# Kernel tuning notes

Hardware: AMD Instinct MI355X
Metric: run time of the kernel (lower is better)

## Reference

```python
"""Two-layer hybrid decoder trunk (interleaved token mixers, post-norm DeepNorm, adaLN conditioning).

Layer i uses token mixer (i mod 2): 0 -> forgetting attention (FoX), 1 -> sliding-window GQA with
learned attention sinks and partial rotary. Every token mixer is followed by a gated ConvFFN channel
mixer. Every sub-layer is x <- LayerNorm(alpha * x + (1 + gate) * F(x * (1 + scale) + shift)), where
(shift, scale, gate) come from the per-sequence conditioning vector c.

Inputs:  x (BATCH, SEQ, D_MODEL) f32, c (BATCH, D_MODEL) f32, positions (BATCH, SEQ) int32, weights.
Output:  (BATCH, SEQ, D_MODEL).
"""
import jax, jax.numpy as jnp
from jax import lax

D_MODEL = 2048
BATCH = 8
SEQ = 2048
DEPTH = 2

N_MIXERS = 2
N_FOX = (DEPTH + 1) // 2
N_SWA = DEPTH // 2
Q_BLOCK = 128

FOX_HEADS = 16
FOX_HEAD_DIM = D_MODEL // FOX_HEADS
FOX_WIDTH = FOX_HEADS * FOX_HEAD_DIM

SWA_HEAD_DIM = 64
SWA_Q_HEADS = D_MODEL // SWA_HEAD_DIM
SWA_KV_HEADS = SWA_Q_HEADS // 8
SWA_GROUP = SWA_Q_HEADS // SWA_KV_HEADS
SWA_WINDOW = 128
ROPE_THETA = 500000.0
ROPE_DIM = SWA_HEAD_DIM // 4

D_FF = 5632
CONV_WIDTH = 3

DEEPNORM_ALPHA = (2.0 * DEPTH) ** 0.25
DEEPNORM_BETA = (8.0 * DEPTH) ** -0.25
LN_EPS = 1e-5
ADA_SCALE = 0.2
MAX_POS_OFFSET = 4096


def layer_norm(x, g, b):
    xf = x.astype(jnp.float32)
    mu = jnp.mean(xf, axis=-1, keepdims=True)
    var = jnp.mean(jnp.square(xf - mu), axis=-1, keepdims=True)
    y = (xf - mu) * lax.rsqrt(var + LN_EPS)
    return (y * g.astype(jnp.float32) + b.astype(jnp.float32)).astype(x.dtype)


def rope_partial(t, pos):
    inv_freq = ROPE_THETA ** (-jnp.arange(0, ROPE_DIM, 2, dtype=jnp.float32) / ROPE_DIM)
    ang = pos.astype(jnp.float32)[..., None] * inv_freq
    cos = jnp.cos(ang)[:, :, None, :]
    sin = jnp.sin(ang)[:, :, None, :]
    tr = t[..., :ROPE_DIM].astype(jnp.float32)
    t1, t2 = tr[..., :ROPE_DIM // 2], tr[..., ROPE_DIM // 2:]
    rot = jnp.concatenate([t1 * cos - t2 * sin, t2 * cos + t1 * sin], axis=-1)
    return jnp.concatenate([rot.astype(t.dtype), t[..., ROPE_DIM:]], axis=-1)


def fox_attention(h, w_in, b_f, w_o):
    """Forgetting attention: softmax(q k^T / sqrt(d) + C_t - C_s) v, C = cumsum log sigmoid(forget logits)."""
    B, S, _ = h.shape
    H, dh = FOX_HEADS, FOX_HEAD_DIM
    proj = h @ w_in
    q = proj[..., :FOX_WIDTH].reshape(B, S, H, dh)
    k = proj[..., FOX_WIDTH:2 * FOX_WIDTH].reshape(B, S, H, dh)
    v = proj[..., 2 * FOX_WIDTH:3 * FOX_WIDTH].reshape(B, S, H, dh)
    f_logit = proj[..., 3 * FOX_WIDTH:] + b_f
    log_f = jax.nn.log_sigmoid(f_logit.astype(jnp.float32))
    cum = jnp.cumsum(log_f, axis=1).transpose(0, 2, 1)
    nb = S // Q_BLOCK
    q_blocks = q.reshape(B, nb, Q_BLOCK, H, dh).transpose(1, 0, 2, 3, 4)
    cq_blocks = cum.reshape(B, H, nb, Q_BLOCK).transpose(2, 0, 1, 3)
    key_pos = jnp.arange(S)
    scale = FOX_HEAD_DIM ** -0.5

    def one_block(args):
        qb, cqb, bi = args
        s = jnp.einsum('bqhd,bkhd->bhqk', qb, k).astype(jnp.float32) * scale
        s = s + cqb[..., None] - cum[:, :, None, :]
        q_pos = bi * Q_BLOCK + jnp.arange(Q_BLOCK)
        causal = key_pos[None, :] <= q_pos[:, None]
        s = jnp.where(causal, s, -jnp.inf)
        p = jax.nn.softmax(s, axis=-1).astype(v.dtype)
        return jnp.einsum('bhqk,bkhd->bqhd', p, v)

    o = lax.map(one_block, (q_blocks, cq_blocks, jnp.arange(nb)))
    o = o.transpose(1, 0, 2, 3, 4).reshape(B, S, FOX_WIDTH)
    return o @ w_o


def swa_attention(h, pos, w_in, sinks, w_o):
    """Causal sliding-window GQA (window 128) with per-head sink logits, banded 128-blocks."""
    B, S, _ = h.shape
    Hq, Hk, G, dh = SWA_Q_HEADS, SWA_KV_HEADS, SWA_GROUP, SWA_HEAD_DIM
    proj = h @ w_in
    q = proj[..., :Hq * dh].reshape(B, S, Hq, dh)
    k = proj[..., Hq * dh:(Hq + Hk) * dh].reshape(B, S, Hk, dh)
    v = proj[..., (Hq + Hk) * dh:].reshape(B, S, Hk, dh)
    q = rope_partial(q, pos)
    k = rope_partial(k, pos)
    nb = S // Q_BLOCK
    qb = q.reshape(B, nb, Q_BLOCK, Hk, G, dh)

    def band(t):
        tb = t.reshape(B, nb, Q_BLOCK, Hk, dh)
        prev = jnp.concatenate([jnp.zeros_like(tb[:, :1]), tb[:, :-1]], axis=1)
        return jnp.concatenate([prev, tb], axis=2)

    kb, vb = band(k), band(v)
    s = jnp.einsum('bnqhgd,bnkhd->bnhgqk', qb, kb).astype(jnp.float32) * (dh ** -0.5)
    qi = jnp.arange(Q_BLOCK)[:, None]
    kj = jnp.arange(2 * Q_BLOCK)[None, :]
    rel = qi + Q_BLOCK - kj
    key_abs = (jnp.arange(nb) * Q_BLOCK)[:, None] - Q_BLOCK + kj
    mask = (rel >= 0)[None] & (rel < SWA_WINDOW)[None] & (key_abs[:, None, :] >= 0)
    s = jnp.where(mask[None, :, None, None], s, -jnp.inf)
    sink = jnp.broadcast_to(sinks.astype(jnp.float32).reshape(1, 1, Hk, G, 1, 1), s.shape[:-1] + (1,))
    p = jax.nn.softmax(jnp.concatenate([s, sink], axis=-1), axis=-1)[..., :-1].astype(v.dtype)
    o = jnp.einsum('bnhgqk,bnkhd->bnqhgd', p, vb).reshape(B, S, Hq * dh)
    return o @ w_o


def conv_ffn(h, w_up, conv_w, conv_b, w_down):
    """Gated MLP with causal depthwise conv (width 3) between up-projection and SiLU gate."""
    S = h.shape[1]
    u = h @ w_up
    up = jnp.pad(u, ((0, 0), (CONV_WIDTH - 1, 0), (0, 0)))
    u = sum(up[:, j:j + S] * conv_w[j] for j in range(CONV_WIDTH)) + conv_b
    g, val = u[..., :D_FF], u[..., D_FF:]
    return (jax.nn.silu(g) * val) @ w_down


def setup_inputs(seed: int = 0) -> dict:
    key = jax.random.key(seed)
    ks = jax.random.split(key, 20)
    f32 = jnp.float32
    n = lambda k, shape, s: (jax.random.normal(k, shape, f32) * s)
    D = D_MODEL
    x = n(ks[0], (BATCH, SEQ, D), 1.0)
    c = n(ks[1], (BATCH, D), 1.0)
    offset = jax.random.randint(ks[2], (BATCH, 1), 0, MAX_POS_OFFSET, dtype=jnp.int32)
    positions = (offset + jnp.arange(SEQ, dtype=jnp.int32)[None, :]).astype(jnp.int32)
    fox_w_in = n(ks[3], (N_FOX, D, 3 * FOX_WIDTH + FOX_HEADS), D ** -0.5)
    fox_b_f = n(ks[4], (N_FOX, FOX_HEADS), 0.1)
    fox_w_o = n(ks[5], (N_FOX, FOX_WIDTH, D), FOX_WIDTH ** -0.5 * DEEPNORM_BETA)
    swa_w_in = n(ks[6], (N_SWA, D, (SWA_Q_HEADS + 2 * SWA_KV_HEADS) * SWA_HEAD_DIM), D ** -0.5)
    swa_sinks = n(ks[7], (N_SWA, SWA_Q_HEADS), 0.5)
    swa_w_o = n(ks[8], (N_SWA, SWA_Q_HEADS * SWA_HEAD_DIM, D), (SWA_Q_HEADS * SWA_HEAD_DIM) ** -0.5 * DEEPNORM_BETA)
    ada_w = n(ks[9], (DEPTH, D, 6 * D), ADA_SCALE * D ** -0.5)
    ada_b = n(ks[10], (DEPTH, 6 * D), 0.02)
    ffn_w_up = n(ks[11], (DEPTH, D, 2 * D_FF), D ** -0.5)
    ffn_conv_w = n(ks[12], (DEPTH, CONV_WIDTH, 2 * D_FF), CONV_WIDTH ** -0.5)
    ffn_conv_b = n(ks[13], (DEPTH, 2 * D_FF), 0.02)
    ffn_w_down = n(ks[14], (DEPTH, D_FF, D), D_FF ** -0.5 * DEEPNORM_BETA)
    ln_mix_g = 1.0 + n(ks[15], (DEPTH, D), 0.02)
    ln_mix_b = n(ks[16], (DEPTH, D), 0.02)
    ln_ffn_g = 1.0 + n(ks[17], (DEPTH, D), 0.02)
    ln_ffn_b = n(ks[18], (DEPTH, D), 0.02)
    return {"x": x, "c": c, "positions": positions,
            "fox_w_in": fox_w_in, "fox_b_f": fox_b_f, "fox_w_o": fox_w_o,
            "swa_w_in": swa_w_in, "swa_sinks": swa_sinks, "swa_w_o": swa_w_o,
            "ada_w": ada_w, "ada_b": ada_b,
            "ffn_w_up": ffn_w_up, "ffn_conv_w": ffn_conv_w, "ffn_conv_b": ffn_conv_b, "ffn_w_down": ffn_w_down,
            "ln_mix_g": ln_mix_g, "ln_mix_b": ln_mix_b, "ln_ffn_g": ln_ffn_g, "ln_ffn_b": ln_ffn_b}


def reference(x, c, positions, fox_w_in, fox_b_f, fox_w_o, swa_w_in, swa_sinks, swa_w_o,
              ada_w, ada_b, ffn_w_up, ffn_conv_w, ffn_conv_b, ffn_w_down,
              ln_mix_g, ln_mix_b, ln_ffn_g, ln_ffn_b):
    c_act = jax.nn.silu(c)
    for i in range(DEPTH):
        mod = c_act @ ada_w[i] + ada_b[i]
        sh1, sc1, g1, sh2, sc2, g2 = jnp.split(mod[:, None, :], 6, axis=-1)
        h = x * (1.0 + sc1) + sh1
        j = i // N_MIXERS
        if i % N_MIXERS == 0:
            y = fox_attention(h, fox_w_in[j], fox_b_f[j], fox_w_o[j])
        else:
            y = swa_attention(h, positions, swa_w_in[j], swa_sinks[j], swa_w_o[j])
        x = layer_norm(DEEPNORM_ALPHA * x + (1.0 + g1) * y, ln_mix_g[i], ln_mix_b[i])
        h = x * (1.0 + sc2) + sh2
        y = conv_ffn(h, ffn_w_up[i], ffn_conv_w[i], ffn_conv_b[i], ffn_w_down[i])
        x = layer_norm(DEEPNORM_ALPHA * x + (1.0 + g2) * y, ln_ffn_g[i], ln_ffn_b[i])
    return x
```

## Files before the change

kernel.hip:

```cpp
#include <hip/hip_runtime.h>
#include <hip/hip_cooperative_groups.h>
#include <cstdio>
#include <cstdint>
#include <cmath>
namespace cg = cooperative_groups;
__device__ __forceinline__ int opaque_tid() { int t = threadIdx.x; asm volatile("" : "+v"(t)); return t & 511; }
namespace pg8 {
#define PG8_LAS __attribute__((address_space(3)))
typedef unsigned short bf16_t;
typedef short bf16x8 __attribute__((ext_vector_type(8)));
typedef float f32x4 __attribute__((ext_vector_type(4)));
typedef unsigned u32x4 __attribute__((ext_vector_type(4)));
typedef unsigned u32x2 __attribute__((ext_vector_type(2)));
constexpr int BM = 256, BK = 64, HALF = 128, HTB = HALF * BK * 2  , STAGE_BYTES = 8 * HTB, NXCD = 8, WGM = 8;

__host__ __device__ __forceinline__ int lds_byte(int r, int c) { const int st = (r >> 4) * 2 + (c >> 5), rr = r & 15, cc = c & 31, ob = rr * 64 + cc * 2; return st * 1024 + (ob ^ (((ob >> 9) & 1) << 5)); }
__host__ __device__ __forceinline__ void stage_rc(int b, int& R, int& C) { const int st = b / 1024, sb = b % 1024, swz = sb ^ (((sb >> 9) & 1) << 5); R = (st >> 1) * 16 + swz / 64; C = (st & 1) * 32 + (swz % 64) / 2; }
__host__ __device__ __forceinline__ int perm32(int rho) { const int n = rho >> 4, i = rho & 15; return 8 * (i >> 2) + 4 * n + (i & 3); }

struct Unit { int pm, pn; };
struct Gemm { const bf16_t* A; const bf16_t* Bt; int M, N, K; };

struct StaticOrder {
    int nM, nN, nwg, G, c;
// ... 415 lines not shown
    for (int d0 = 0; d0 < 8; ++d0) S.qr[d0] = load8(qb_ + qoff + d0 * 16); }
    SBAR();
    finishSM(pA0, pA1, alA, l_reg, pa0, pa1, pa2, pa3); SBAR();
    pv_tile<0>(o, vb0, pa0, pa1, pa2, pa3);
    if (even) { MASKT(pB0, pB1, NT - 1); partialSM(pB0, pB1, m_reg, mnB, alB); __syncthreads(); RESC(alB);
        finishSM(pB0, pB1, alB, l_reg, pa0, pa1, pa2, pa3); SBAR(); pv_tile<1>(o, vb0, pa0, pa1, pa2, pa3); }
    SBAR(); SEAM_K0();
    if (hi == 0) li_l[r32] = l_reg; asm volatile("s_waitcnt lgkmcnt(0)" ::: "memory");
    float rli[16];
#pragma unroll
    for (int r = 0; r < 16; ++r) rli[r] = __builtin_amdgcn_rcpf(li_l[crow(r, hi)]);
    bf16* Ow = cur.O + (size_t)(wid * QBLK) * PITCH; const unsigned ooff = 4 * hi * PITCH + r32;
#pragma unroll
    for (int r = 0; r < 16; ++r) { const int orow = crow(r, hi);
#pragma unroll
        for (int d0 = 0; d0 < 4; ++d0) { const float v = o[d0][r] * rli[r];
            const float vn = __shfl_xor(v, 1);
            if ((r32 & 1) == 0) *(unsigned*)(Ow + ((r & 3) + 8 * (r >> 2)) * PITCH + d0 * 32 + ooff) = cvtpk(v, vn); } }
    __syncthreads();
#undef RESC
#undef KBASE
#undef MASKT
#undef SEAM_K0
#undef HALF_STEP
}
#undef ROW
#undef VMW
#undef VMWN
#undef SLOAD_H
#undef SWRITE_HK
#undef SWRITE_HV
#undef SWRITE_H
}
namespace swa {
typedef unsigned short bf16;
typedef short bf16x8 __attribute__((ext_vector_type(8)));
typedef short s16x4 __attribute__((ext_vector_type(4)));
typedef float f32x16 __attribute__((ext_vector_type(16)));
typedef float f32x4 __attribute__((ext_vector_type(4)));
typedef unsigned u32x4 __attribute__((ext_vector_type(4)));
#define SLAS __attribute__((address_space(3)))
using fox::cvtpk;
constexpr int QKVP = 2560, OP = 2048, KROW = 144;
constexpr int LDS_K = 0, LDS_V = 256 * KROW, LDS_WS = LDS_V + 256 * 64 * 2, LDS_BYTES = LDS_WS + 8 * 256;
__device__ __forceinline__ int v_st2(int k, int c) { const int kk = (k & ~0xC) | ((k & 4) << 1) | ((k & 8) >> 1); return ((kk >> 3) * 2 + (c >> 5)) * 512 + ((kk & 7) * 32 + (c & 31)) * 2; }
__device__ __forceinline__ float bf_lo(unsigned w) { return __uint_as_float(w << 16); }
__device__ __forceinline__ float bf_hi(unsigned w) { return __uint_as_float(w & 0xffff0000u); }
__device__ __forceinline__ u32x4 rope8(u32x4 own, u32x4 oth, const float* tab, bool second) {
    const f32x4 c0 = *(const f32x4*)(tab), c1 = *(const f32x4*)(tab + 4), s0 = *(const f32x4*)(tab + 8), s1 = *(const f32x4*)(tab + 12);
    const float sg = second ? 1.f : -1.f;
    float cs[8] = {c0[0], c0[1], c0[2], c0[3], c1[0], c1[1], c1[2], c1[3]}, sn[8] = {s0[0], s0[1], s0[2], s0[3], s1[0], s1[1], s1[2], s1[3]};
    u32x4 r;
#pragma unroll
    for (int i = 0; i < 4; ++i) { const float a0 = bf_lo(own[i]), a1 = bf_hi(own[i]), b0 = bf_lo(oth[i]), b1 = bf_hi(oth[i]);
        const float o0 = a0 * cs[2 * i] + sg * b0 * sn[2 * i], o1 = a1 * cs[2 * i + 1] + sg * b1 * sn[2 * i + 1];
        r[i] = fox::cvtpk(o0, o1); }
    return r;
}
__device__ __forceinline__ void unit(int b, int n, int hk, const bf16* QKV, bf16* O, const float* rope, const float* sinks, char* lds) {
    const int tid = opaque_tid(), wid = __builtin_amdgcn_readfirstlane(tid >> 6), lane = tid & 63, r32 = lane & 31, hi = lane >> 5;
    const bf16* base = QKV + (size_t)(b * 2048) * QKVP;
    SLAS char* l3 = (SLAS char*)lds;
#pragma unroll
    for (int i = 0; i < 4; ++i) { const int row = i * 64 + (tid >> 3), c = tid & 7, s = 128 * (n - 1) + row; const bool valid = s >= 0;
        u32x4 kv = {0u, 0u, 0u, 0u}, vv = {0u, 0u, 0u, 0u};
        if (valid) { kv = *(const u32x4*)(base + (size_t)s * QKVP + 2048 + hk * 64 + 8 * c); vv = *(const u32x4*)(base + (size_t)s * QKVP + 2304 + hk * 64 + 8 * c); }
        u32x4 ot; ot[0] = __shfl_xor(kv[0], 1); ot[1] = __shfl_xor(kv[1], 1); ot[2] = __shfl_xor(kv[2], 1); ot[3] = __shfl_xor(kv[3], 1);
        if (c < 2 && valid) kv = rope8(kv, ot, rope + (size_t)(b * 2048 + s) * 16, c == 1);
        *(SLAS u32x4*)(l3 + LDS_K + row * KROW + c * 16) = kv;
        *(SLAS u32x4*)(l3 + LDS_V + v_st2(row, 8 * c)) = vv; }
    __syncthreads();
    const int hq = hk * 8 + wid;
    const float sinkL = sinks[hq] * 1.4426950408889634f;
    constexpr float C2 = 0.125f * 1.4426950408889634f;
    const int vb0 = LDS_V + fox::v_rd_base(lane);
    SLAS float* li_l = (SLAS float*)(l3 + LDS_WS + wid * 256);
    for (int c4 = 0; c4 < 4; ++c4) {
        const int qrow = b * 2048 + 128 * n + 32 * c4 + r32;
        bf16x8 qr[4];
#pragma unroll
        for (int ks = 0; ks < 4; ++ks) qr[ks] = *(const bf16x8*)(base + (size_t)(128 * n + 32 * c4 + r32) * QKVP + hq * 64 + 16 * ks + 8 * hi);
        { u32x4 own = __builtin_bit_cast(u32x4, qr[0]); u32x4 ot; ot[0] = __shfl_xor(own[0], 32); ot[1] = __shfl_xor(own[1], 32); ot[2] = __shfl_xor(own[2], 32); ot[3] = __shfl_xor(own[3], 32);
          own = rope8(own, ot, rope + (size_t)qrow * 16, hi == 1); qr[0] = __builtin_bit_cast(bf16x8, own); }
        f32x16 p[5];
#pragma unroll
        for (int jb = 0; jb < 5; ++jb) { p[jb] = f32x16{};
            const SLAS char* kp = l3 + LDS_K + (32 * c4 + 32 * jb + r32) * KROW + hi * 16;
#pragma unroll
            for (int ks = 0; ks < 4; ++ks) { const bf16x8 a = *(const SLAS bf16x8*)(kp + ks * 32); p[jb] = __builtin_amdgcn_mfma_f32_32x32x16_bf16(a, qr[ks], p[jb], 0, 0, 0); } }
        float mx = sinkL;
#pragma unroll
        for (int jb = 0; jb < 5; ++jb) { const bool dead = (n == 0) && (c4 + jb < 4);
#pragma unroll
            for (int r = 0; r < 16; ++r) { const int rel = r32 + 128 - 32 * jb - fox::crow(r, hi); const bool ok = ((unsigned)rel < 128u) && !dead;
                const float t = ok ? p[jb][r] * C2 : -__builtin_inff(); p[jb][r] = t; mx = fmaxf(mx, t); } }
        { auto rr = __builtin_amdgcn_permlane32_swap(__float_as_uint(mx), __float_as_uint(mx), false, false); mx = fmaxf(__uint_as_float(rr[0]), __uint_as_float(rr[1])); }
        float ps = 0.f;
#pragma unroll
        for (int jb = 0; jb < 5; ++jb)
#pragma unroll
            for (int r = 0; r < 16; ++r) { const float e = __builtin_amdgcn_exp2f(p[jb][r] - mx); p[jb][r] = e; ps += e; }
        { auto rr = __builtin_amdgcn_permlane32_swap(__float_as_uint(ps), __float_as_uint(ps), false, false); ps = __uint_as_float(rr[0]) + __uint_as_float(rr[1]); }
        ps += __builtin_amdgcn_exp2f(sinkL - mx);
        f32x16 o[2]; o[0] = f32x16{}; o[1] = f32x16{};
#pragma unroll
        for (int jb = 0; jb < 5; ++jb) { bf16x8 pa0, pa1; PK4(p[jb], 0, pa0); PK4(p[jb], 8, pa1);
            const SLAS char* vp = l3 + vb0 + (2 * c4 + 2 * jb) * 2048;
#pragma unroll
            for (int d0 = 0; d0 < 2; ++d0) {
                const s16x4 l0 = __builtin_bit_cast(s16x4, __builtin_amdgcn_ds_read_tr16_b64_v4i16((SLAS s16x4*)(vp + d0 * 512)));
                const s16x4 h0 = __builtin_bit_cast(s16x4, __builtin_amdgcn_ds_read_tr16_b64_v4i16((SLAS s16x4*)(vp + d0 * 512 + 1024)));
                const s16x4 l1 = __builtin_bit_cast(s16x4, __builtin_amdgcn_ds_read_tr16_b64_v4i16((SLAS s16x4*)(vp + d0 * 512 + 2048)));
                const s16x4 h1 = __builtin_bit_cast(s16x4, __builtin_amdgcn_ds_read_tr16_b64_v4i16((SLAS s16x4*)(vp + d0 * 512 + 3072)));
                o[d0] = __builtin_amdgcn_mfma_f32_32x32x16_bf16(pa0, (bf16x8){l0[0], l0[1], l0[2], l0[3], h0[0], h0[1], h0[2], h0[3]}, o[d0], 0, 0, 0);
                o[d0] = __builtin_amdgcn_mfma_f32_32x32x16_bf16(pa1, (bf16x8){l1[0], l1[1], l1[2], l1[3], h1[0], h1[1], h1[2], h1[3]}, o[d0], 0, 0, 0); } }
        if (hi == 0) li_l[r32] = ps;
        asm volatile("s_waitcnt lgkmcnt(0)" ::: "memory");
        bf16* Ow = O + (size_t)(b * 2048 + 128 * n + 32 * c4) * OP + hq * 64;
#pragma unroll
        for (int r = 0; r < 16; ++r) { const int orow = fox::crow(r, hi); const float rl = __builtin_amdgcn_rcpf(li_l[orow]);
#pragma unroll
            for (int d0 = 0; d0 < 2; ++d0) { const float v = o[d0][r] * rl; const float vn = __shfl_xor(v, 1);
                if ((r32 & 1) == 0) *(unsigned*)(Ow + (size_t)orow * OP + d0 * 32 + r32) = fox::cvtpk(v, vn); } }
        asm volatile("s_waitcnt lgkmcnt(0)" ::: "memory");
    }
    __syncthreads();
}
}
#define LAS __attribute__((address_space(3)))
typedef unsigned short bf16_t;
typedef float f32x4 __attribute__((ext_vector_type(4)));
typedef unsigned u32x4 __attribute__((ext_vector_type(4)));
typedef unsigned u32x2 __attribute__((ext_vector_type(2)));
typedef short bf16x8 __attribute__((ext_vector_type(8)));
constexpr int M = 16384, DM = 2048, SEQ = 2048, NB = 8, DFF = 5632, NFIN = 6160, NSIN = 2560;
constexpr float LN_EPS = 1e-5f, ALPHA = 1.4142135623730951f;
constexpr size_t MiB = 1u << 20;
constexpr size_t WS_MOD = 1 * MiB;
constexpr size_t WS_ROPE = 2 * MiB;
constexpr size_t WS_LOGF = 3 * MiB;
constexpr size_t WS_UBUF = 4 * MiB;
constexpr size_t WS_WFIN = 16 * MiB;
constexpr size_t WS_WFO = 42 * MiB;
constexpr size_t WS_WSIN = 50 * MiB;
constexpr size_t WS_WSO = 60 * MiB;
constexpr size_t WS_WUP = 68 * MiB;
constexpr size_t WS_WDN = 156 * MiB;
constexpr size_t WS_H = 200 * MiB;
constexpr size_t WS_Z = 264 * MiB;
constexpr size_t WS_Q = 392 * MiB;
constexpr size_t WS_K = 456 * MiB, WS_V = 520 * MiB;
constexpr size_t WS_O = 584 * MiB;
constexpr size_t WS_END = 648 * MiB;
constexpr int LDS_HALO = 131072, LDS_PTAB = 139264, LDS_BYTES = 147456;

__device__ __forceinline__ unsigned pk2(float lo, float hi) { return pg8::cvt_pk_bf16(lo, hi); }
__device__ __forceinline__ float wave_sum(float v) {
#pragma unroll
    for (int o = 1; o < 64; o <<= 1) v += __shfl_xor(v, o);
    return v;
}
__device__ __forceinline__ int perm_up(int n) { const int half = n >= DFF ? 1 : 0, ch = n - half * DFF; return (ch >> 7) * 256 + half * 128 + (ch & 127); }
template <int MODE> __device__ __forceinline__ void tr_item(const float* W, int K, int N, bf16_t* WT, LAS float* scr, int item, int lane) {
    const int nblk = (N + 31) / 32, kb = item / nblk, nb = item % nblk, k0 = 64 * kb, n0 = 32 * nb;
    const int nn = n0 + (lane & 31); const bool ok = nn < N;
#pragma unroll 8
    for (int i = 0; i < 32; ++i) { const int kk = 2 * i + (lane >> 5); scr[kk * 33 + (lane & 31)] = ok ? W[(size_t)(k0 + kk) * N + nn] : 0.f; }
    asm volatile("s_waitcnt lgkmcnt(0)" ::: "memory");
    const int c = lane & 7;
#pragma unroll
    for (int j = 0; j < 4; ++j) { const int n = (lane >> 3) + 8 * j; const LAS float* s = scr + (8 * c) * 33 + n;
        u32x4 o; o.x = pk2(s[0 * 33], s[1 * 33]); o.y = pk2(s[2 * 33], s[3 * 33]); o.z = pk2(s[4 * 33], s[5 * 33]); o.w = pk2(s[6 * 33], s[7 * 33]);
        const int ng = n0 + n; if (ng < N) { const int dr = MODE == 1 ? perm_up(ng) : ng; *(u32x4*)(WT + (size_t)dr * K + k0 + 8 * c) = o; } }
    asm volatile("s_waitcnt lgkmcnt(0)" ::: "memory");
}
__device__ __forceinline__ float log_sigmoid(float x) { return fminf(x, 0.f) - log1pf(expf(-fabsf(x))); }

#ifndef PH
#define PH 0xFFFF
#endif
#define ON(k) ((PH >> (k)) & 1)
struct Args { const void* in[19]; float* out; unsigned char* ws; };
__device__ __forceinline__ const void* ldp(LAS unsigned long long* ptab, int i) { const unsigned long long v = ptab[i];
    const unsigned lo = __builtin_amdgcn_readfirstlane((unsigned)v), hi = __builtin_amdgcn_readfirstlane((unsigned)(v >> 32)); return (const void*)(const __attribute__((address_space(1))) void*)(((unsigned long long)hi << 32) | lo); }

__global__ void __launch_bounds__(512, 2) fwd_kernel(Args a) {
    extern __shared__ __attribute__((aligned(16))) unsigned char lds[];
    cg::grid_group grid = cg::this_grid();
#define tid (opaque_tid())
#define lane (opaque_tid() & 63)
#define wid (__builtin_amdgcn_readfirstlane(opaque_tid() >> 6))
    constexpr int G = 256, NGW = G * 8;
#define bid ((int)blockIdx.x)
#define vcu ((bid % 8) * (G / 8) + bid / 8)
#define gw (bid * 8 + wid)
    LAS unsigned long long* ptab = (LAS unsigned long long*)(lds + LDS_PTAB);
    if (tid < 19) ptab[tid] = (unsigned long long)a.in[tid];
    if (tid == 19) ptab[19] = (unsigned long long)a.out;
    if (tid == 20) ptab[20] = (unsigned long long)a.ws;
    __syncthreads();
#define LDP(i) ldp(ptab, (i))
#define x_in ((const float*)LDP(0))
#define c_in ((const float*)LDP(1))
#define pos_in ((const int*)LDP(2))
#define fox_w_in ((const float*)LDP(3))
#define fox_b_f ((const float*)LDP(4))
#define fox_w_o ((const float*)LDP(5))
#define swa_w_in ((const float*)LDP(6))
#define swa_sinks ((const float*)LDP(7))
#define swa_w_o ((const float*)LDP(8))
#define ada_w ((const float*)LDP(9))
#define ada_b ((const float*)LDP(10))
#define ffn_w_up ((const float*)LDP(11))
#define ffn_conv_w ((const float*)LDP(12))
#define ffn_conv_b ((const float*)LDP(13))
#define ffn_w_down ((const float*)LDP(14))
#define ln_mix_g ((const float*)LDP(15))
#define ln_mix_b ((const float*)LDP(16))
#define ln_ffn_g ((const float*)LDP(17))
#define ln_ffn_b ((const float*)LDP(18))
#define xcur ((float*)LDP(19))
#define WSP ((unsigned char*)LDP(20))
#define mod ((float*)(WSP + WS_MOD))
#define rope ((float*)(WSP + WS_ROPE))
#define logf_ ((float*)(WSP + WS_LOGF))
#define ubuf ((float*)(WSP + WS_UBUF))
#define Wfin ((bf16_t*)(WSP + WS_WFIN))
#define Wfo ((bf16_t*)(WSP + WS_WFO))
#define Wsin ((bf16_t*)(WSP + WS_WSIN))
#define Wso ((bf16_t*)(WSP + WS_WSO))
#define Wup ((bf16_t*)(WSP + WS_WUP))
#define Wdn ((bf16_t*)(WSP + WS_WDN))
#define Hb ((bf16_t*)(WSP + WS_H))
#define Zb ((float*)(WSP + WS_Z))
#define Qb ((bf16_t*)(WSP + WS_Q))
#define Kb ((bf16_t*)(WSP + WS_K))
#define Vb ((bf16_t*)(WSP + WS_V))
#define Ob ((bf16_t*)(WSP + WS_O))
#define Actb Qb

    if (ON(0)) {
        const int i = bid * 512 + tid;
        float* rope_ = rope; const int* pos_ = pos_in;
        if (i < M * 8) { const int m = i >> 3, f = i & 7; const float inv = (float)pow(500000.0, -(double)f / 8.0); const float ang = (float)pos_[m] * inv;
            rope_[m * 16 + f] = (float)cos((double)ang); rope_[m * 16 + 8 + f] = (float)sin((double)ang); }
    }
    if (ON(1) && bid < 192) {
        LAS float* sc = (LAS float*)lds; LAS float* red = (LAS float*)(lds + 65536);
        const float* cin_ = c_in; const float* adaw_ = ada_w; const float* adab_ = ada_b; float* mod_ = mod;
        for (int i = tid; i < NB * DM; i += 512) { const int b = i >> 11, k = i & 2047; const float v = cin_[i]; sc[k * 8 + b] = v / (1.f + expf(-v)); }
        __syncthreads();
        const int l = bid / 96, n0 = (bid % 96) * 128, kq = tid >> 5, cl = tid & 31;
        const float* W = adaw_ + (size_t)l * DM * 12288 + n0 + 4 * cl;
        f32x4 acc[8];
#pragma unroll
        for (int b = 0; b < 8; ++b) acc[b] = (f32x4){0.f, 0.f, 0.f, 0.f};
#pragma unroll 4
        for (int kk = 0; kk < 128; ++kk) { const int k = kq + 16 * kk; const f32x4 w = *(const f32x4*)(W + (size_t)k * 12288);
            const f32x4 s0 = *(const LAS f32x4*)(sc + k * 8), s1 = *(const LAS f32x4*)(sc + k * 8 + 4);
            acc[0] += w * s0[0]; acc[1] += w * s0[1]; acc[2] += w * s0[2]; acc[3] += w * s0[3]; acc[4] += w * s1[0]; acc[5] += w * s1[1]; acc[6] += w * s1[2]; acc[7] += w * s1[3]; }
#pragma unroll
        for (int b = 0; b < 8; ++b) *(LAS f32x4*)(red + (kq * 8 + b) * 128 + 4 * cl) = acc[b];
        __syncthreads();
        for (int o = tid; o < 1024; o += 512) { const int b = o >> 7, col = o & 127; float s = 0.f;
#pragma unroll
            for (int q = 0; q < 16; ++q) s += red[(q * 8 + b) * 128 + col];
            mod_[(size_t)(l * 8 + b) * 12288 + n0 + col] = s + adab_[l * 12288 + n0 + col]; }
        __syncthreads();
    }
    if (ON(2)) {
        LAS float* scr = (LAS float*)(lds + wid * 16384);
        const float* p_fin = fox_w_in; const float* p_fo = fox_w_o; const float* p_sin = swa_w_in; const float* p_so = swa_w_o; const float* p_up = ffn_w_up; const float* p_dn = ffn_w_down; unsigned char* wsl = WSP;
        constexpr int I_FIN = 32 * 193, I_SQ = 32 * 64, I_SIN = 32 * 80, I_UP = 32 * 352, I_DN = 88 * 64;
        constexpr int NITEMS = I_FIN + 2 * I_SQ + I_SIN + 2 * I_UP + 2 * I_DN;
        for (int it = gw; it < NITEMS; it += NGW) {
            int r = it;
            if (r < I_FIN) { tr_item<0>(p_fin, DM, NFIN, (bf16_t*)(wsl + WS_WFIN), scr, r, lane); continue; } r -= I_FIN;
            if (r < I_SQ) { tr_item<0>(p_fo, DM, DM, (bf16_t*)(wsl + WS_WFO), scr, r, lane); continue; } r -= I_SQ;
            if (r < I_SIN) { tr_item<0>(p_sin, DM, NSIN, (bf16_t*)(wsl + WS_WSIN), scr, r, lane); continue; } r -= I_SIN;
            if (r < I_SQ) { tr_item<0>(p_so, DM, DM, (bf16_t*)(wsl + WS_WSO), scr, r, lane); continue; } r -= I_SQ;
            if (r < 2 * I_UP) { const int l = r / I_UP; tr_item<1>(p_up + (size_t)l * DM * 2 * DFF, DM, 2 * DFF, (bf16_t*)(wsl + WS_WUP) + (size_t)l * 2 * DFF * DM, scr, r - l * I_UP, lane); continue; } r -= 2 * I_UP;
            { const int l = r / I_DN; tr_item<0>(p_dn + (size_t)l * DFF * DM, DFF, DM, (bf16_t*)(wsl + WS_WDN) + (size_t)l * DM * DFF, scr, r - l * I_DN, lane); }
        }
    }
    grid.sync();

    for (int l = 0; l < 2; ++l) {
#define modl (mod + (size_t)l * 8 * 12288)
        if (ON(3) && l == 0) {
            const float* xin_ = x_in; const float* mod0_ = modl; bf16_t* hb_ = Hb;
            for (int m = gw; m < M; m += NGW) { const float* sh = mod0_ + (size_t)(m >> 11) * 12288; const float* scv = sh + 2048;
                const f32x4* xr = (const f32x4*)(xin_ + (size_t)m * DM) + lane; u32x2* ho = (u32x2*)(hb_ + (size_t)m * DM) + lane;
#pragma unroll
                for (int j = 0; j < 8; ++j) { const f32x4 v = xr[64 * j], s = *((const f32x4*)scv + lane + 64 * j), t = *((const f32x4*)sh + lane + 64 * j);
                    const f32x4 h = v * (s + 1.0f) + t; u32x2 w; w.x = pk2(h[0], h[1]); w.y = pk2(h[2], h[3]); ho[64 * j] = w; } }
            grid.sync();
        }
        if (l == 0) {
            if (ON(4) && wid < 4) { const int m0 = (bid * 4 + wid) * 16; const bf16_t* hb_ = Hb; const bf16_t* wf_ = Wfin; const float* bfp_ = fox_b_f; float* lfo_ = logf_;
                if (m0 < M) { const bf16_t* ap = hb_ + (size_t)(m0 + (lane & 15)) * DM + 8 * (lane >> 4); const bf16_t* bp = wf_ + (size_t)(6144 + (lane & 15)) * DM + 8 * (lane >> 4);
                    f32x4 c0 = {0.f, 0.f, 0.f, 0.f}, c1 = c0, c2 = c0, c3 = c0;
#pragma unroll 2
                    for (int kk = 0; kk < 64; kk += 4) {
                        c0 = __builtin_amdgcn_mfma_f32_16x16x32_bf16(*(const bf16x8*)(ap + kk * 32), *(const bf16x8*)(bp + kk * 32), c0, 0, 0, 0);
                        c1 = __builtin_amdgcn_mfma_f32_16x16x32_bf16(*(const bf16x8*)(ap + kk * 32 + 32), *(const bf16x8*)(bp + kk * 32 + 32), c1, 0, 0, 0);
                        c2 = __builtin_amdgcn_mfma_f32_16x16x32_bf16(*(const bf16x8*)(ap + kk * 32 + 64), *(const bf16x8*)(bp + kk * 32 + 64), c2, 0, 0, 0);
                        c3 = __builtin_amdgcn_mfma_f32_16x16x32_bf16(*(const bf16x8*)(ap + kk * 32 + 96), *(const bf16x8*)(bp + kk * 32 + 96), c3, 0, 0, 0); }
                    const f32x4 cs = (c0 + c1) + (c2 + c3); const float bf = bfp_[lane & 15];
#pragma unroll
                    for (int r = 0; r < 4; ++r) lfo_[(size_t)(m0 + (lane >> 4) * 4 + r) * 16 + (lane & 15)] = log_sigmoid(cs[r] + bf); } }
            if (ON(5)) { pg8::Gemm g{Hb, Wfin, M, 6144, DM}; pg8::StaticOrder S; S.init(M, 6144, G, bid);
              pg8::EpiBf16 E{Qb, DM, DM, (size_t)(WS_K - WS_Q) / 2};
              pg8::gemm_phase<pg8::EpiBf16, pg8::StaticOrder, true, true>((LAS unsigned char*)lds, g, S, E); }
            grid.sync();
            if (ON(6)) {
                fox::Seam S;
                auto mk = [](int j, int vcu_, const bf16_t* Q, const bf16_t* K, const bf16_t* V, bf16_t* O, const float* lf) {
                    const int item = vcu_ + 256 * (j >> 1), bh = item >> 2, xq = item & 3, qb = (j & 1) ? 7 - xq : xq, b = bh >> 4, h = bh & 15;
                    fox::BlockRef r; const size_t ro = (size_t)(b * SEQ) * DM + h * 128;
                    r.Q = Q + ro + (size_t)(qb * 256) * DM; r.K = K + ro; r.V = V + ro; r.O = O + ro + (size_t)(qb * 256) * DM; r.lf = lf + (size_t)(b * SEQ) * 16 + h; r.P0 = qb * 256; return r; };
                { const float* lfp_ = logf_;
                  for (int j = 0; j < 4; ++j) { const fox::BlockRef r = mk(j, vcu, nullptr, nullptr, nullptr, nullptr, lfp_); fox::key_bias(r, (char*)lds, j); } }
                int vc2 = vcu; asm volatile("" : "+s"(vc2));
                const bf16_t* q_ = Qb; const bf16_t* k_ = Kb; const bf16_t* v_ = Vb; bf16_t* o_ = Ob;
                fox::BlockRef cur = mk(0, vc2, q_, k_, v_, o_, nullptr);
                fox::prime(cur, (char*)lds, S);
                for (int j = 0; j < 4; ++j) { const fox::BlockRef nxt = (j < 3) ? mk(j + 1, vc2, q_, k_, v_, o_, nullptr) : cur;
                    fox::block(cur, nxt, (char*)lds, S, j); cur = nxt; }
            }
            grid.sync();
        } else {
            if (ON(7)) { pg8::Gemm g{Hb, Wsin, M, NSIN, DM}; pg8::StaticOrder S; S.init(M, NSIN, G, bid);
              pg8::EpiBf16 E{Qb, NSIN, 0, 0};
              pg8::gemm_phase<pg8::EpiBf16, pg8::StaticOrder, true, true>((LAS unsigned char*)lds, g, S, E); }
            grid.sync();
            if (ON(8)) { const bf16_t* qkv_ = Qb; bf16_t* o_ = Ob; const float* rp_ = rope; const float* sk_ = swa_sinks;
              for (int u = vcu; u < 512; u += G) { const int hk = u & 3, n = (u >> 2) & 15, b = u >> 6; swa::unit(b, n, hk, qkv_, o_, rp_, sk_, (char*)lds); } }
            grid.sync();
        }
        if (ON(9)) { pg8::Gemm g{Ob, l == 0 ? Wfo : Wso, M, DM, DM}; pg8::StaticOrder S; S.init(M, DM, G, bid);
          pg8::EpiZ E{l == 0 ? x_in : xcur, Zb, modl + 2 * 2048, ALPHA};
          pg8::gemm_phase<pg8::EpiZ, pg8::StaticOrder, true, true>((LAS unsigned char*)lds, g, S, E); }
        grid.sync();
#define LN_PHASE(GV, BV, SHV, SCV, WRITE_H) do { const float* zb_ = Zb; float* xc_ = xcur; bf16_t* hb_ = Hb; const float* gv_ = (GV); const float* bv_ = (BV); const float* shv_ = (SHV); const float* scv_ = (SCV); \
        for (int m = gw; m < M; m += NGW) { const f32x4* zr = (const f32x4*)(zb_ + (size_t)m * DM) + lane; f32x4 v[8]; float s = 0.f; \
            _Pragma("unroll") for (int j = 0; j < 8; ++j) { v[j] = zr[64 * j]; s += (v[j][0] + v[j][1]) + (v[j][2] + v[j][3]); } \
            const float mean = wave_sum(s) * (1.f / DM); float s2 = 0.f; \
            _Pragma("unroll") for (int j = 0; j < 8; ++j) { v[j] = v[j] - mean; s2 += (v[j][0] * v[j][0] + v[j][1] * v[j][1]) + (v[j][2] * v[j][2] + v[j][3] * v[j][3]); } \
            const float rstd = 1.f / sqrtf(wave_sum(s2) * (1.f / DM) + LN_EPS); \
            f32x4* xo = (f32x4*)(xc_ + (size_t)m * DM) + lane; u32x2* ho = (u32x2*)(hb_ + (size_t)m * DM) + lane; \
            const float* shp = shv_ + (size_t)(m >> 11) * 12288; const float* scp = scv_ + (size_t)(m >> 11) * 12288; \
            _Pragma("unroll") for (int j = 0; j < 8; ++j) { const f32x4 gg = *((const f32x4*)gv_ + lane + 64 * j), bb = *((const f32x4*)bv_ + lane + 64 * j); \
                const f32x4 y = v[j] * rstd * gg + bb; xo[64 * j] = y; \
                if (WRITE_H) { const f32x4 sv = *((const f32x4*)scp + lane + 64 * j), tv = *((const f32x4*)shp + lane + 64 * j); const f32x4 h = y * (sv + 1.0f) + tv; \
                    u32x2 w; w.x = pk2(h[0], h[1]); w.y = pk2(h[2], h[3]); ho[64 * j] = w; } } } } while (0)
        if (ON(10)) LN_PHASE(ln_mix_g + l * DM, ln_mix_b + l * DM, modl + 3 * 2048, modl + 4 * 2048, true);
        grid.sync();
        if (ON(11)) { pg8::Gemm g{Hb, Wup + (size_t)l * 2 * DFF * DM, M, 2 * DFF, DM}; pg8::StaticOrder S; S.init(M, 2 * DFF, G, bid);
          pg8::EpiUp E{Actb, ubuf, ffn_conv_w + (size_t)l * 3 * 2 * DFF, ffn_conv_b + (size_t)l * 2 * DFF, (LAS unsigned char*)lds + LDS_HALO};
          pg8::gemm_phase<pg8::EpiUp, pg8::StaticOrder, true, true>((LAS unsigned char*)lds, g, S, E); }
        grid.sync();
        if (ON(12)) {
            const float* cw = ffn_conv_w + (size_t)l * 3 * 2 * DFF; const float* cb = ffn_conv_b + (size_t)l * 2 * DFF; const float* ub_ = ubuf; bf16_t* act_ = Actb;
            for (int i = bid * 512 + tid; i < 64 * 2 * (DFF / 4); i += G * 512) { const int pm = i / (2 * (DFF / 4)), rem = i % (2 * (DFF / 4)), r = rem / (DFF / 4), c4 = (rem % (DFF / 4)) * 4;
                if ((pm & 7) == 0) continue;
                f32x4 y[2];
#pragma unroll
                for (int hf = 0; hf < 2; ++hf) { const float* up = ub_ + ((size_t)((pm - 1) * 4) * 2 + hf) * DFF + c4; const float* uc = ub_ + ((size_t)(pm * 4) * 2 + hf) * DFF + c4;
                    const f32x4 um2 = *(const f32x4*)(up + (size_t)2 * 2 * DFF), um1 = *(const f32x4*)(up + (size_t)3 * 2 * DFF), u0 = *(const f32x4*)(uc), u1 = *(const f32x4*)(uc + (size_t)2 * DFF);
                    const int ci = hf * DFF + c4; const f32x4 w0 = *(const f32x4*)(cw + ci), w1 = *(const f32x4*)(cw + 2 * DFF + ci), w2 = *(const f32x4*)(cw + 4 * DFF + ci), b4 = *(const f32x4*)(cb + ci);
                    y[hf] = (r == 0) ? (w0 * um2 + w1 * um1 + w2 * u0 + b4) : (w0 * um1 + w1 * u0 + w2 * u1 + b4); }
                float o[4];
#pragma unroll
                for (int e = 0; e < 4; ++e) { const float gq = y[0][e]; o[e] = gq / (1.f + expf(-gq)) * y[1][e]; }
                u32x2 w; w.x = pk2(o[0], o[1]); w.y = pk2(o[2], o[3]); *(u32x2*)(act_ + (size_t)(pm * 256 + r) * DFF + c4) = w; }
        }
        grid.sync();
        if (ON(13)) { pg8::Gemm g{Actb, Wdn + (size_t)l * DM * DFF, M, DM, DFF}; pg8::StaticOrder S; S.init(M, DM, G, bid);
          pg8::EpiZ E{xcur, Zb, modl + 5 * 2048, ALPHA};
          pg8::gemm_phase<pg8::EpiZ, pg8::StaticOrder, true, true>((LAS unsigned char*)lds, g, S, E); }
        grid.sync();
        if (!ON(14)) {} else if (l == 0) { LN_PHASE(ln_ffn_g, ln_ffn_b, mod + (size_t)8 * 12288, mod + (size_t)8 * 12288 + 2048, true); grid.sync(); }
        else { LN_PHASE(ln_ffn_g + DM, ln_ffn_b + DM, mod, mod, false); }
    }
}

extern "C" void kernel_launch(void* const* d_in, const int* in_sizes, int n_in, void* d_out, int out_size, void* d_ws, size_t ws_size, hipStream_t stream) {
    static int grid = 0;
    if (grid == 0) {
        if (n_in != 19 || out_size != M * DM || ws_size < WS_END) { fprintf(stderr, "kernel_launch: unexpected shapes (n_in %d out %d ws %zu)\n", n_in, out_size, ws_size); grid = -1; return; }
        int dev = 0, cus = 0, per_cu = 0;
        (void)hipGetDevice(&dev); (void)hipDeviceGetAttribute(&cus, hipDeviceAttributeMultiprocessorCount, dev);
        if (hipFuncSetAttribute((const void*)fwd_kernel, hipFuncAttributeMaxDynamicSharedMemorySize, LDS_BYTES) != hipSuccess) { fprintf(stderr, "kernel_launch: hipFuncSetAttribute failed\n"); grid = -1; return; }
        if (hipOccupancyMaxActiveBlocksPerMultiprocessor(&per_cu, (const void*)fwd_kernel, 512, LDS_BYTES) != hipSuccess || per_cu < 1) { fprintf(stderr, "kernel_launch: occupancy query says %d\n", per_cu); per_cu = 1; }
        (void)hipGetLastError();
        if (cus != 256) fprintf(stderr, "kernel_launch: %d CUs (built for 256)\n", cus);
        grid = 256;
    }
    if (grid < 0) return;
    Args a{};
    for (int i = 0; i < 19; ++i) a.in[i] = d_in[i];
    a.out = (float*)d_out; a.ws = (unsigned char*)d_ws;
    void* params[] = {&a};
    const hipError_t e = hipLaunchCooperativeKernel((const void*)fwd_kernel, dim3(grid), dim3(512), params, LDS_BYTES, stream);
    if (e != hipSuccess) fprintf(stderr, "kernel_launch: cooperative launch failed: %s\n", hipGetErrorString(e));
}
```

Baseline: 4.247 ms.

## Replace cooperative grid.sync with hierarchical per-XCD atomic barrier

Replaces most cooperative-groups grid syncs with a custom two-level barrier. Blocks first arrive on a per-XCD counter, then one leader per XCD arrives on a top-level counter, and waiters spin with s_sleep on generation words. The aim is to cut cross-die atomic traffic and barrier latency across the many phase boundaries. It adds a workspace memset before each launch, a timeout escape path, and correctness risk from the hand-rolled memory fences.

Measured after the change: 3.895 ms. 1.09x faster.

```diff
diff --git a/kernel.hip b/kernel.hip
--- a/kernel.hip
+++ b/kernel.hip
@@ -591,7 +591,7 @@
 constexpr size_t WS_K = 456 * MiB, WS_V = 520 * MiB;
 constexpr size_t WS_O = 584 * MiB;
 constexpr size_t WS_END = 648 * MiB;
-constexpr int LDS_HALO = 131072, LDS_PTAB = 139264, LDS_BYTES = 147456;
+constexpr int LDS_HALO = 131072, LDS_PTAB = 139264, LDS_XB = 139264 + 512, LDS_BYTES = 147456;
 
 __device__ __forceinline__ unsigned pk2(float lo, float hi) { return pg8::cvt_pk_bf16(lo, hi); }
 __device__ __forceinline__ float wave_sum(float v) {
@@ -614,6 +614,74 @@
     asm volatile("s_waitcnt lgkmcnt(0)" ::: "memory");
 }
 __device__ __forceinline__ float log_sigmoid(float x) { return fminf(x, 0.f) - log1pf(expf(-fabsf(x))); }
+
+#define XB_TMO      128
+#define XB_XCNT(j)  (256  + 64 * (j))
+#define XB_XSUB(j)  (1280 + 64 * (j))
+#define XB_XGEN(j)  (2304 + 64 * (j))
+#define XB_TOP      3328
+#define XB_TOPGEN   3392
+#define XCD_BAR_WORDS 3456
+#define XB_SPIN_CAP (1u << 18)
+
+__device__ __forceinline__ unsigned xb_ld(unsigned* p)              { return __hip_atomic_load(p, __ATOMIC_RELAXED, __HIP_MEMORY_SCOPE_AGENT); }
+__device__ __forceinline__ unsigned xb_add(unsigned* p, unsigned v) { return __hip_atomic_fetch_add(p, v, __ATOMIC_RELAXED, __HIP_MEMORY_SCOPE_AGENT); }
+__device__ __forceinline__ unsigned xb_xcc_id() { return (unsigned)__builtin_amdgcn_s_getreg((3 << 11) | 20) & 0xFu; }
+#define XB_SPIN(cond, bar) do { unsigned _sp = 0; while (cond) { __builtin_amdgcn_s_sleep(1); \
+    if ((++_sp & 255u) == 0u) { if (xb_ld(&(bar)[XB_TMO])) break; if (_sp > XB_SPIN_CAP) { atomicAdd(&(bar)[XB_TMO], 1u); break; } } } } while (0)
+
+struct XcdBarrier {
+    unsigned* bar; unsigned x;
+    volatile LAS unsigned* st;
+};
+
+__device__ __forceinline__ XcdBarrier xcd_barrier_post(unsigned* bar, volatile LAS unsigned* st) {
+    XcdBarrier b; b.bar = bar; b.x = xb_xcc_id(); b.st = st;
+    if (threadIdx.x == 0) (void)xb_add(&bar[XB_XCNT(b.x)], 1u);
+    return b;
+}
+__device__ __forceinline__ void xcd_barrier_complete(unsigned* bar, unsigned x, unsigned& nloc, unsigned& nx) {
+    const unsigned G = gridDim.x * gridDim.y * gridDim.z;
+    unsigned sum, cnt, mine, sp = 0u;
+    for (;;) {
+        sum = 0u; cnt = 0u; mine = 0u;
+#pragma unroll
+        for (unsigned j = 0; j < 16; ++j) { const unsigned c = xb_ld(&bar[XB_XCNT(j)]); sum += c; cnt += (c > 0u) ? 1u : 0u; mine = (j == x) ? c : mine; }
+        if (sum == G) break;
+        __builtin_amdgcn_s_sleep(1);
+        if ((++sp & 255u) == 0u) { if (xb_ld(&bar[XB_TMO])) break; if (sp > XB_SPIN_CAP) { atomicAdd(&bar[XB_TMO], 1u); break; } }
+    }
+    nloc = mine > 0u ? mine : 1u; nx = cnt > 0u ? cnt : 1u;
+}
+
+__device__ __forceinline__ void xcd_barrier(const XcdBarrier& b) {
+    asm volatile("s_waitcnt vmcnt(0)" ::: "memory");
+    __syncthreads();
+    if (threadIdx.x == 0) {
+        unsigned* bar = b.bar;
+        __builtin_amdgcn_s_waitcnt(0);
+        unsigned nloc = b.st[0], nx = b.st[1];
+        if (nloc == 0u) { xcd_barrier_complete(bar, b.x, nloc, nx); b.st[0] = nloc; b.st[1] = nx; }
+        const unsigned old = xb_add(&bar[XB_XSUB(b.x)], 1u);
+        const unsigned gen = old / nloc;
+        if (old + 1u == (gen + 1u) * nloc) {
+            __builtin_amdgcn_fence(__ATOMIC_RELEASE, "agent");
+            asm volatile("s_waitcnt vmcnt(0)" ::: "memory");
+            const unsigned og = xb_add(&bar[XB_TOP], 1u);
+            const unsigned tg = og / nx;
+            if (og + 1u == (tg + 1u) * nx) xb_add(&bar[XB_TOPGEN], 1u);
+            else XB_SPIN(xb_ld(&bar[XB_TOPGEN]) == tg, bar);
+            __builtin_amdgcn_fence(__ATOMIC_ACQUIRE, "agent");
+            xb_add(&bar[XB_XGEN(b.x)], 1u);
+            asm volatile("s_waitcnt vmcnt(0)" ::: "memory");
+        } else {
+            XB_SPIN(xb_ld(&bar[XB_XGEN(b.x)]) == gen, bar);
+            __builtin_amdgcn_fence(__ATOMIC_ACQUIRE, "agent");
+            asm volatile("s_waitcnt vmcnt(0)" ::: "memory");
+        }
+    }
+    __syncthreads();
+}
 
 #ifndef PH
 #define PH 0xFFFF
@@ -637,7 +705,10 @@
     if (tid < 19) ptab[tid] = (unsigned long long)a.in[tid];
     if (tid == 19) ptab[19] = (unsigned long long)a.out;
     if (tid == 20) ptab[20] = (unsigned long long)a.ws;
-    __syncthreads();
+    if (tid == 21) { ((LAS unsigned*)(lds + LDS_XB))[0] = 0u; ((LAS unsigned*)(lds + LDS_XB))[1] = 0u; }
+    __syncthreads();
+    (void)xcd_barrier_post((unsigned*)a.ws, (volatile LAS unsigned*)(lds + LDS_XB));
+#define GBAR() do { XcdBarrier b_; b_.bar = (unsigned*)WSP; b_.x = xb_xcc_id(); b_.st = (volatile LAS unsigned*)(lds + LDS_XB); xcd_barrier(b_); } while (0)
 #define LDP(i) ldp(ptab, (i))
 #define x_in ((const float*)LDP(0))
 #define c_in ((const float*)LDP(1))
@@ -733,7 +804,7 @@
 #pragma unroll
                 for (int j = 0; j < 8; ++j) { const f32x4 v = xr[64 * j], s = *((const f32x4*)scv + lane + 64 * j), t = *((const f32x4*)sh + lane + 64 * j);
                     const f32x4 h = v * (s + 1.0f) + t; u32x2 w; w.x = pk2(h[0], h[1]); w.y = pk2(h[2], h[3]); ho[64 * j] = w; } }
-            grid.sync();
+            GBAR();
         }
         if (l == 0) {
             if (ON(4) && wid < 4) { const int m0 = (bid * 4 + wid) * 16; const bf16_t* hb_ = Hb; const bf16_t* wf_ = Wfin; const float* bfp_ = fox_b_f; float* lfo_ = logf_;
@@ -751,7 +822,7 @@
             if (ON(5)) { pg8::Gemm g{Hb, Wfin, M, 6144, DM}; pg8::StaticOrder S; S.init(M, 6144, G, bid);
               pg8::EpiBf16 E{Qb, DM, DM, (size_t)(WS_K - WS_Q) / 2};
               pg8::gemm_phase<pg8::EpiBf16, pg8::StaticOrder, true, true>((LAS unsigned char*)lds, g, S, E); }
-            grid.sync();
+            GBAR();
             if (ON(6)) {
                 fox::Seam S;
                 auto mk = [](int j, int vcu_, const bf16_t* Q, const bf16_t* K, const bf16_t* V, bf16_t* O, const float* lf) {
@@ -767,20 +838,20 @@
                 for (int j = 0; j < 4; ++j) { const fox::BlockRef nxt = (j < 3) ? mk(j + 1, vc2, q_, k_, v_, o_, nullptr) : cur;
                     fox::block(cur, nxt, (char*)lds, S, j); cur = nxt; }
             }
-            grid.sync();
+            GBAR();
         } else {
             if (ON(7)) { pg8::Gemm g{Hb, Wsin, M, NSIN, DM}; pg8::StaticOrder S; S.init(M, NSIN, G, bid);
               pg8::EpiBf16 E{Qb, NSIN, 0, 0};
               pg8::gemm_phase<pg8::EpiBf16, pg8::StaticOrder, true, true>((LAS unsigned char*)lds, g, S, E); }
-            grid.sync();
+            GBAR();
             if (ON(8)) { const bf16_t* qkv_ = Qb; bf16_t* o_ = Ob; const float* rp_ = rope; const float* sk_ = swa_sinks;
               for (int u = vcu; u < 512; u += G) { const int hk = u & 3, n = (u >> 2) & 15, b = u >> 6; swa::unit(b, n, hk, qkv_, o_, rp_, sk_, (char*)lds); } }
-            grid.sync();
+            GBAR();
         }
         if (ON(9)) { pg8::Gemm g{Ob, l == 0 ? Wfo : Wso, M, DM, DM}; pg8::StaticOrder S; S.init(M, DM, G, bid);
           pg8::EpiZ E{l == 0 ? x_in : xcur, Zb, modl + 2 * 2048, ALPHA};
           pg8::gemm_phase<pg8::EpiZ, pg8::StaticOrder, true, true>((LAS unsigned char*)lds, g, S, E); }
-        grid.sync();
+        GBAR();
 #define LN_PHASE(GV, BV, SHV, SCV, WRITE_H) do { const float* zb_ = Zb; float* xc_ = xcur; bf16_t* hb_ = Hb; const float* gv_ = (GV); const float* bv_ = (BV); const float* shv_ = (SHV); const float* scv_ = (SCV); \
         for (int m = gw; m < M; m += NGW) { const f32x4* zr = (const f32x4*)(zb_ + (size_t)m * DM) + lane; f32x4 v[8]; float s = 0.f; \
             _Pragma("unroll") for (int j = 0; j < 8; ++j) { v[j] = zr[64 * j]; s += (v[j][0] + v[j][1]) + (v[j][2] + v[j][3]); } \
@@ -794,11 +865,11 @@
                 if (WRITE_H) { const f32x4 sv = *((const f32x4*)scp + lane + 64 * j), tv = *((const f32x4*)shp + lane + 64 * j); const f32x4 h = y * (sv + 1.0f) + tv; \
                     u32x2 w; w.x = pk2(h[0], h[1]); w.y = pk2(h[2], h[3]); ho[64 * j] = w; } } } } while (0)
         if (ON(10)) LN_PHASE(ln_mix_g + l * DM, ln_mix_b + l * DM, modl + 3 * 2048, modl + 4 * 2048, true);
-        grid.sync();
+        GBAR();
         if (ON(11)) { pg8::Gemm g{Hb, Wup + (size_t)l * 2 * DFF * DM, M, 2 * DFF, DM}; pg8::StaticOrder S; S.init(M, 2 * DFF, G, bid);
           pg8::EpiUp E{Actb, ubuf, ffn_conv_w + (size_t)l * 3 * 2 * DFF, ffn_conv_b + (size_t)l * 2 * DFF, (LAS unsigned char*)lds + LDS_HALO};
           pg8::gemm_phase<pg8::EpiUp, pg8::StaticOrder, true, true>((LAS unsigned char*)lds, g, S, E); }
-        grid.sync();
+        GBAR();
         if (ON(12)) {
             const float* cw = ffn_conv_w + (size_t)l * 3 * 2 * DFF; const float* cb = ffn_conv_b + (size_t)l * 2 * DFF; const float* ub_ = ubuf; bf16_t* act_ = Actb;
             for (int i = bid * 512 + tid; i < 64 * 2 * (DFF / 4); i += G * 512) { const int pm = i / (2 * (DFF / 4)), rem = i % (2 * (DFF / 4)), r = rem / (DFF / 4), c4 = (rem % (DFF / 4)) * 4;
@@ -814,12 +885,12 @@
                 for (int e = 0; e < 4; ++e) { const float gq = y[0][e]; o[e] = gq / (1.f + expf(-gq)) * y[1][e]; }
                 u32x2 w; w.x = pk2(o[0], o[1]); w.y = pk2(o[2], o[3]); *(u32x2*)(act_ + (size_t)(pm * 256 + r) * DFF + c4) = w; }
         }
-        grid.sync();
+        GBAR();
         if (ON(13)) { pg8::Gemm g{Actb, Wdn + (size_t)l * DM * DFF, M, DM, DFF}; pg8::StaticOrder S; S.init(M, DM, G, bid);
           pg8::EpiZ E{xcur, Zb, modl + 5 * 2048, ALPHA};
           pg8::gemm_phase<pg8::EpiZ, pg8::StaticOrder, true, true>((LAS unsigned char*)lds, g, S, E); }
-        grid.sync();
-        if (!ON(14)) {} else if (l == 0) { LN_PHASE(ln_ffn_g, ln_ffn_b, mod + (size_t)8 * 12288, mod + (size_t)8 * 12288 + 2048, true); grid.sync(); }
+        GBAR();
+        if (!ON(14)) {} else if (l == 0) { LN_PHASE(ln_ffn_g, ln_ffn_b, mod + (size_t)8 * 12288, mod + (size_t)8 * 12288 + 2048, true); GBAR(); }
         else { LN_PHASE(ln_ffn_g + DM, ln_ffn_b + DM, mod, mod, false); }
     }
 }
@@ -837,6 +908,7 @@
         grid = 256;
     }
     if (grid < 0) return;
+    if (hipMemsetAsync(d_ws, 0, 16384, stream) != hipSuccess) { fprintf(stderr, "kernel_launch: memset failed\n"); return; }
     Args a{};
     for (int i = 0; i < 19; ++i) a.in[i] = d_in[i];
     a.out = (float*)d_out; a.ws = (unsigned char*)d_ws;
```
